# Kernel optimization log

Measured on AMD Instinct MI355X. Metric: run time of the kernel, lower is better.

## Reference

```python
import math
import jax, jax.numpy as jnp
from jax import lax
import numpy as np

D_MODEL = 1024
BATCH = 8
SEQ = 2048
DEPTH = 4

CTX_LEN = 256
GRID_W = 64
N_EVEN = (DEPTH + 1) // 2
N_ODD = DEPTH // 2

A_HEADS = 4
A_DQK = 64
A_DV = 2 * A_DQK
A_WIDTH = A_HEADS * A_DV
B_HEADS = 4
B_DK = 64
B_DV = 128
B_WIDTH = B_HEADS * B_DV
B_GATE_RANK = 16
B_GATE_NORM = 16.0
C_HEADS = 8
C_DH = D_MODEL // C_HEADS
C_WIDTH = C_HEADS * C_DH

CHUNK = 64
Q_BLOCK = 128
ROPE_BASE = 10000.0
EPS = 1e-6
D_FF = ((8 * D_MODEL + 3 * 256 - 1) // (3 * 256)) * 256

EVEN_SIZES = (2 * A_HEADS * A_DQK, 2 * A_HEADS * A_DQK, A_WIDTH,
              B_HEADS * B_DK, B_HEADS * B_DK, B_WIDTH, B_WIDTH, 2 * B_GATE_RANK)
EVEN_COLS = sum(EVEN_SIZES)
EVEN_SPLITS = tuple(int(s) for s in np.cumsum(EVEN_SIZES)[:-1])
ODD_COLS = 5 * C_WIDTH


F32 = jnp.float32


def rms_norm(x, gain):
    xf = x.astype(F32)
    y = xf * lax.rsqrt(jnp.mean(xf * xf, axis=-1, keepdims=True) + EPS)
    return (y * gain.astype(F32)).astype(x.dtype)


def axial_rope_tables(rows):
    row_ids = jnp.repeat(jnp.arange(rows), GRID_W).astype(F32)
    col_ids = jnp.tile(jnp.arange(GRID_W), rows).astype(F32)
    n_axis = A_DQK // 2
    inv = ROPE_BASE ** (-jnp.arange(0, n_axis, 2, dtype=F32) / n_axis)
    ang = jnp.concatenate([row_ids[:, None] * inv, col_ids[:, None] * inv], axis=-1)
    return jnp.cos(ang), jnp.sin(ang)


def apply_axial_rope(x, cos, sin):
    def rot(u, cs, sn):
        cs = cs[:, None, None, :]
        sn = sn[:, None, None, :]
        u1, u2 = jnp.split(u, 2, axis=-1)
        return jnp.concatenate([u1 * cs - u2 * sn, u2 * cs + u1 * sn], axis=-1)
    xr, xc = jnp.split(x, 2, axis=-1)
    cr, cc = jnp.split(cos, 2, axis=-1)
    sr, sc = jnp.split(sin, 2, axis=-1)
    return jnp.concatenate([rot(xr, cr, sr), rot(xc, cc, sc)], axis=-1).astype(x.dtype)


def diff_attend(q, k, v, lam):
    s = jnp.einsum('bqhcd,bkhcd->bhcqk', q, k).astype(F32) * (A_DQK ** -0.5)
    p = jax.nn.softmax(s, axis=-1)
    a = (p[:, :, 0] - lam * p[:, :, 1]).astype(v.dtype)
    return jnp.einsum('bhqk,bkhe->bqhe', a, v)


def chunked_gated_scan(q, k, v, logf, s0):
    Bn, L, H, _ = q.shape
    dv = v.shape[-1]
    n = L // CHUNK

    def to_chunks(a):
        return jnp.moveaxis(a.reshape(Bn, n, CHUNK, H, a.shape[-1]), 1, 0)

    mask = jnp.tril(jnp.ones((CHUNK, CHUNK), dtype=bool))[None, :, :, None, None]

    def step(S, inp):
        qc, kc, vc, gc = inp
        qf, kf, vf = qc.astype(F32), kc.astype(F32), vc.astype(F32)
        b = jnp.cumsum(gc.astype(F32), axis=1)
        o_inter = jnp.einsum('bthd,bhde->bthe', qf * jnp.exp(b), S)
        rel = b[:, :, None] - b[:, None, :]
        dec = jnp.exp(jnp.where(mask, rel, -jnp.inf))
        att = jnp.einsum('bthd,bshd,btshd->bhts', qf, kf, dec)
        o_intra = jnp.einsum('bhts,bshe->bthe', att, vf)
        b_last = b[:, -1]
        k_dec = kf * jnp.exp(b_last[:, None] - b)
        S_new = jnp.exp(b_last)[..., None] * S + jnp.einsum('bshd,bshe->bhde', k_dec, vf)
        return S_new, (o_inter + o_intra).astype(v.dtype)

    S, o = lax.scan(step, s0.astype(F32), (to_chunks(q), to_chunks(k), to_chunks(v), to_chunks(logf)))
    return jnp.moveaxis(o, 0, 1).reshape(Bn, L, H, dv), S


def bidir_scan(qc, kfc, gfc, kbc, gbc, vc, ql, kfl, gfl, kbl, gbl, vl, need_ctx):
    Bn, _, H, dk = qc.shape
    s0 = jnp.zeros((Bn, H, dk, vc.shape[-1]), F32)
    fl = lambda a: jnp.flip(a, axis=1)
    oc_f, sc_f = chunked_gated_scan(qc, kfc, vc, gfc, s0)
    ol_f, _ = chunked_gated_scan(ql, kfl, vl, gfl, sc_f)
    oc_b, sc_b = chunked_gated_scan(fl(qc), fl(kbc), fl(vc), fl(gbc), s0)
    ol_b, _ = chunked_gated_scan(fl(ql), fl(kbl), fl(vl), fl(gbl), sc_b)
    ol = ol_f + fl(ol_b)
    oc = oc_f + fl(oc_b) if need_ctx else None
    return oc, ol


def prep_even(p, qk_gain, w_gate_up, b_gate_up):
    Bn, L = p.shape[:2]
    aq, ak, av, bq, bk, bv, bg, blr = jnp.split(p, EVEN_SPLITS, axis=-1)
    aq = rms_norm(aq.reshape(Bn, L, A_HEADS, 2, A_DQK), qk_gain[0])
    ak = rms_norm(ak.reshape(Bn, L, A_HEADS, 2, A_DQK), qk_gain[1])
    av = av.reshape(Bn, L, A_HEADS, A_DV)
    bq = bq.reshape(Bn, L, B_HEADS, B_DK) * (B_DK ** -0.5)
    bk = bk.reshape(Bn, L, B_HEADS, B_DK)
    bv = bv.reshape(Bn, L, B_HEADS, B_DV)
    lr_f, lr_b = jnp.split(blr, 2, axis=-1)
    gk_f = (jax.nn.log_sigmoid((lr_f @ w_gate_up[0] + b_gate_up[0]).astype(F32)) / B_GATE_NORM).reshape(Bn, L, B_HEADS, B_DK)
    gk_b = (jax.nn.log_sigmoid((lr_b @ w_gate_up[1] + b_gate_up[1]).astype(F32)) / B_GATE_NORM).reshape(Bn, L, B_HEADS, B_DK)
    return aq, ak, av, (bq, bk, gk_f, bk, gk_b, bv), bg


def even_mixer(pc, pl, rope_cos, rope_sin, qk_gain, lam, sub_gain, lambda_init,
               w_gate_up, b_gate_up, gla_gain, need_ctx):
    qc, kc, vc, bc, bgc = prep_even(pc, qk_gain, w_gate_up, b_gate_up)
    ql, kl, vl, bl, bgl = prep_even(pl, qk_gain, w_gate_up, b_gate_up)
    ql = apply_axial_rope(ql, rope_cos, rope_sin)
    kl = apply_axial_rope(kl, rope_cos, rope_sin)
    k_all = jnp.concatenate([kc, kl], axis=1)
    v_all = jnp.concatenate([vc, vl], axis=1)
    Bn, T = ql.shape[:2]
    nb = T // Q_BLOCK
    q_blocks = jnp.moveaxis(ql.reshape(Bn, nb, Q_BLOCK, A_HEADS, 2, A_DQK), 1, 0)
    o_blocks = lax.map(lambda qb: diff_attend(qb, k_all, v_all, lam), q_blocks)
    oa_l = jnp.moveaxis(o_blocks, 0, 1).reshape(Bn, T, A_HEADS, A_DV)

    def post_a(o):
        return (rms_norm(o, sub_gain) * (1.0 - lambda_init)).reshape(o.shape[0], o.shape[1], A_WIDTH)

    def post_b(o, g):
        return (rms_norm(o, gla_gain) * jax.nn.silu(g).reshape(o.shape)).reshape(o.shape[0], o.shape[1], B_WIDTH)

    ob_c, ob_l = bidir_scan(*bc, *bl, need_ctx)
    ol = jnp.concatenate([post_a(oa_l), post_b(ob_l, bgl)], axis=-1)
    oc = None
    if need_ctx:
        oa_c = diff_attend(qc, kc, vc, lam)
        oc = jnp.concatenate([post_a(oa_c), post_b(ob_c, bgc)], axis=-1)
    return oc, ol


def prep_odd(p, lb_f, lb_b):
    Bn, L = p.shape[:2]
    hd = lambda a: a.reshape(Bn, L, C_HEADS, C_DH)
    q, ff, fb, i, g = jnp.split(p, 5, axis=-1)
    q = hd(jax.nn.silu(q)) * (C_DH ** -0.5)
    f_f = lb_f + (1.0 - lb_f) * jax.nn.sigmoid(ff.astype(F32))
    f_b = lb_b + (1.0 - lb_b) * jax.nn.sigmoid(fb.astype(F32))
    return (q, hd(1.0 - f_f), hd(jnp.log(f_f)), hd(1.0 - f_b), hd(jnp.log(f_b)), hd(i)), g


def odd_mixer(pc, pl, lb_f, lb_b, out_gain, need_ctx):
    sc, gc = prep_odd(pc, lb_f, lb_b)
    sl, gl = prep_odd(pl, lb_f, lb_b)
    oc, ol = bidir_scan(*sc, *sl, need_ctx)

    def post(o, g):
        return (rms_norm(o, out_gain) * jax.nn.silu(g).reshape(o.shape)).reshape(o.shape[0], o.shape[1], C_WIDTH)

    return (post(oc, gc) if need_ctx else None), post(ol, gl)


def swiglu(h, w_in, w_out):
    gate, up = jnp.split(h @ w_in, 2, axis=-1)
    return (jax.nn.silu(gate) * up) @ w_out


def setup_inputs(seed: int = 0) -> dict:
    key = jax.random.key(seed)
    ks = jax.random.split(key, 24)
    D = D_MODEL
    nrm = lambda k, shape, scale: jax.random.normal(k, shape, jnp.float32) * scale
    return {
        "x": nrm(ks[0], (BATCH, SEQ, D), 1.0),
        "c": nrm(ks[1], (BATCH, D), 1.0),
        "ctx": nrm(ks[2], (BATCH, CTX_LEN, D), 1.0),
        "c_ctx": nrm(ks[3], (D,), 1.0),
        "w_ada": nrm(ks[4], (DEPTH, D, 6 * D), 0.5 * D ** -0.5),
        "b_ada": nrm(ks[5], (DEPTH, 6 * D), 0.02),
        "norm1_gain": 1.0 + nrm(ks[6], (DEPTH, D), 0.02),
        "norm2_gain": 1.0 + nrm(ks[7], (DEPTH, D), 0.02),
        "w_in_even": nrm(ks[8], (N_EVEN, D, EVEN_COLS), D ** -0.5),
        "qk_gain_a": 1.0 + nrm(ks[9], (N_EVEN, 2, A_DQK), 0.02),
        "lambda_a": nrm(ks[10], (N_EVEN, 4, A_DQK), 0.1),
        "subln_gain_a": 1.0 + nrm(ks[11], (N_EVEN, A_DV), 0.02),
        "w_gate_up_b": nrm(ks[12], (N_EVEN, 2, B_GATE_RANK, B_HEADS * B_DK), B_GATE_RANK ** -0.5),
        "b_gate_up_b": nrm(ks[13], (N_EVEN, 2, B_HEADS * B_DK), 0.01),
        "onorm_gain_b": 1.0 + nrm(ks[14], (N_EVEN, B_DV), 0.02),
        "w_out_even": nrm(ks[15], (N_EVEN, A_WIDTH + B_WIDTH, D), (A_WIDTH + B_WIDTH) ** -0.5),
        "w_in_odd": nrm(ks[16], (N_ODD, D, ODD_COLS), D ** -0.5),
        "lb_raw_c": nrm(ks[17], (2, DEPTH, C_WIDTH), 0.5),
        "onorm_gain_c": 1.0 + nrm(ks[18], (N_ODD, C_DH), 0.02),
        "w_out_odd": nrm(ks[19], (N_ODD, C_WIDTH, D), C_WIDTH ** -0.5),
        "w_ffn_in": nrm(ks[20], (DEPTH, D, 2 * D_FF), D ** -0.5),
        "w_ffn_out": nrm(ks[21], (DEPTH, D_FF, D), D_FF ** -0.5),
    }


def reference(x, c, ctx, c_ctx, w_ada, b_ada, norm1_gain, norm2_gain, w_in_even, qk_gain_a,
              lambda_a, subln_gain_a, w_gate_up_b, b_gate_up_b, onorm_gain_b, w_out_even,
              w_in_odd, lb_raw_c, onorm_gain_c, w_out_odd, w_ffn_in, w_ffn_out):
    rows = x.shape[1] // GRID_W
    rope_cos, rope_sin = axial_rope_tables(rows)
    lb_p = jax.nn.softmax(lb_raw_c.astype(F32), axis=1)
    lower_bounds = jnp.cumsum(lb_p, axis=1) - lb_p[:, :1]
    z = ctx
# ... rest of the reference not shown
```

## Files before the change

kernel.hip:

```cpp
#include <hip/hip_runtime.h>
#include <hip/hip_cooperative_groups.h>
#include <cstdio>
namespace cg = cooperative_groups;

#ifndef DYNQ
#define DYNQ 1
#endif
#ifndef EXP1
#define EXP1 0
#endif
#ifndef EXP2
#define EXP2 0
#endif
#ifndef DBL_MASK
#define DBL_MASK 0
#endif
#ifndef ONE_LAUNCH
#define ONE_LAUNCH 1
#endif

typedef unsigned short bf16_t;
typedef short bf16x8 __attribute__((ext_vector_type(8)));
typedef short s16x4 __attribute__((ext_vector_type(4)));
typedef float f32x4 __attribute__((ext_vector_type(4)));
typedef float f32x16 __attribute__((ext_vector_type(16)));
#define DI __device__ __forceinline__

__device__ const float ROPE_CS[64][16] = {
  {1.00000000e+00f,1.00000000e+00f,1.00000000e+00f,1.00000000e+00f,1.00000000e+00f,1.00000000e+00f,1.00000000e+00f,1.00000000e+00f,1.00000000e+00f,1.00000000e+00f,1.00000000e+00f,1.00000000e+00f,1.00000000e+00f,1.00000000e+00f,1.00000000e+00f,1.00000000e+00f},
  {5.40302277e-01f,8.46009135e-01f,9.50415254e-01f,9.84230220e-01f,9.95004177e-01f,9.98419285e-01f,9.99500036e-01f,9.99841869e-01f,9.99949992e-01f,9.99984205e-01f,9.99994993e-01f,9.99998391e-01f,9.99999523e-01f,9.99999821e-01f,9.99999940e-01f,1.00000000e+00f},
  {-4.16146845e-01f,4.31462824e-01f,8.06578398e-01f,9.37418282e-01f,9.80066597e-01f,9.93682086e-01f,9.98000681e-01f,9.99367595e-01f,9.99800026e-01f,9.99936759e-01f,9.99979973e-01f,9.99993682e-01f,9.99997973e-01f,9.99999344e-01f,9.99999821e-01f,9.99999940e-01f},
  {-9.89992499e-01f,-1.15966164e-01f,5.82753658e-01f,8.61040652e-01f,9.55336511e-01f,9.85803485e-01f,9.95503366e-01f,9.98577297e-01f,9.99550045e-01f,9.99857724e-01f,9.99954998e-01f,9.99985754e-01f,9.99995530e-01f,9.99998569e-01f,9.99999523e-01f,9.99999881e-01f},
  {-6.53643608e-01f,-6.27679706e-01f,3.01137477e-01f,7.57506192e-01f,9.21060979e-01f,9.74808276e-01f,9.92010653e-01f,9.97471273e-01f,9.99200106e-01f,9.99747038e-01f,9.99920011e-01f,9.99974728e-01f,9.99992013e-01f,9.99997497e-01f,9.99999225e-01f,9.99999762e-01f},
  {2.83662200e-01f,-9.46079254e-01f,-1.03423381e-02f,6.30080283e-01f,8.77582550e-01f,9.60731268e-01f,9.87526000e-01f,9.96049762e-01f,9.98750269e-01f,9.99604762e-01f,9.99875009e-01f,9.99960482e-01f,9.99987483e-01f,9.99996066e-01f,9.99998748e-01f,9.99999583e-01f},
  {9.60170269e-01f,-9.73103702e-01f,-3.20796400e-01f,4.82782036e-01f,8.25335622e-01f,9.43616986e-01f,9.82053936e-01f,9.94313300e-01f,9.98200536e-01f,9.99430835e-01f,9.99819994e-01f,9.99943078e-01f,9.99981999e-01f,9.99994338e-01f,9.99998212e-01f,9.99999404e-01f},
  {7.53902256e-01f,-7.00429797e-01f,-5.99437475e-01f,3.20257008e-01f,7.64842212e-01f,9.23519433e-01f,9.75599885e-01f,9.92262423e-01f,9.97551024e-01f,9.99225318e-01f,9.99755025e-01f,9.99922514e-01f,9.99975502e-01f,9.99992251e-01f,9.99997556e-01f,9.99999225e-01f},
  {-1.45500034e-01f,-2.12036446e-01f,-8.18632424e-01f,1.47631213e-01f,6.96706712e-01f,9.00502324e-01f,9.68170285e-01f,9.89897788e-01f,9.96801734e-01f,9.98988271e-01f,9.99680042e-01f,9.99898791e-01f,9.99967992e-01f,9.99989867e-01f,9.99996781e-01f,9.99998987e-01f},
  {-9.11130250e-01f,3.41660261e-01f,-9.56644177e-01f,-2.96507962e-02f,6.21609926e-01f,8.74638259e-01f,9.59772646e-01f,9.87220109e-01f,9.95952725e-01f,9.98719573e-01f,9.99595046e-01f,9.99871910e-01f,9.99959528e-01f,9.99987185e-01f,9.99995947e-01f,9.99998748e-01f},
  {-8.39071512e-01f,7.90131867e-01f,-9.99786079e-01f,-2.05997631e-01f,5.40302277e-01f,8.46009135e-01f,9.50415313e-01f,9.84230220e-01f,9.95004177e-01f,9.98419285e-01f,9.99500036e-01f,9.99841869e-01f,9.99949992e-01f,9.99984205e-01f,9.99994993e-01f,9.99998391e-01f},
  {4.42569796e-03f,9.95257378e-01f,-9.43779767e-01f,-3.75847399e-01f,4.53596085e-01f,8.14705312e-01f,9.40107584e-01f,9.80929136e-01f,9.93956089e-01f,9.98087406e-01f,9.99395072e-01f,9.99808669e-01f,9.99939501e-01f,9.99980867e-01f,9.99993920e-01f,9.99998093e-01f},
  {8.43853951e-01f,8.93861592e-01f,-7.94179380e-01f,-5.33843040e-01f,3.62357706e-01f,7.80825913e-01f,9.28859890e-01f,9.77317870e-01f,9.92808640e-01f,9.97723997e-01f,9.99280095e-01f,9.99772310e-01f,9.99927998e-01f,9.99977231e-01f,9.99992788e-01f,9.99997735e-01f},
  {9.07446802e-01f,5.17172873e-01f,-5.65820515e-01f,-6.75001681e-01f,2.67498761e-01f,7.44477987e-01f,9.16683376e-01f,9.73397553e-01f,9.91561890e-01f,9.97329056e-01f,9.99155104e-01f,9.99732792e-01f,9.99915481e-01f,9.99973297e-01f,9.99991536e-01f,9.99997318e-01f},
  {1.36737213e-01f,-1.87961515e-02f,-2.81349480e-01f,-7.94870913e-01f,1.69967160e-01f,7.05776393e-01f,9.03590262e-01f,9.69169438e-01f,9.90216017e-01f,9.96902585e-01f,9.99020159e-01f,9.99690115e-01f,9.99902010e-01f,9.99969006e-01f,9.99990225e-01f,9.99996901e-01f},
  {-7.59687901e-01f,-5.48975468e-01f,3.10223512e-02f,-8.89670432e-01f,7.07371980e-02f,6.64843500e-01f,8.89593601e-01f,9.64634836e-01f,9.88771081e-01f,9.96444523e-01f,9.98875201e-01f,9.99644279e-01f,9.99887526e-01f,9.99964416e-01f,9.99988735e-01f,9.99996424e-01f},
  {-9.57659483e-01f,-9.10081089e-01f,3.40318173e-01f,-9.56410050e-01f,-2.91995462e-02f,6.21808827e-01f,8.74707460e-01f,9.59795177e-01f,9.87227261e-01f,9.95954990e-01f,9.98720288e-01f,9.99595284e-01f,9.99872029e-01f,9.99959528e-01f,9.99987185e-01f,9.99995947e-01f},
// ... 151 lines not shown
  float* ts = (float*)smem_raw;
  const int tid = TID();
  const int nkt = K >> 6;
  const int kt = tile % nkt, nt = tile / nkt;
  const int k0 = kt << 6, n0 = nt << 6;
#pragma unroll
  for (int i = 0; i < 2; ++i) {
    const int idx = tid + i * NTHR;
    const int kr = idx >> 4, c4 = idx & 15;
    const int n = n0 + 4 * c4;
    float4 v = make_float4(0.f, 0.f, 0.f, 0.f);
    if (n < N) v = *(const float4*)(src + (size_t)(k0 + kr) * N + n);
    float* t = ts + kr * 65 + 4 * c4;
    t[0] = v.x; t[1] = v.y; t[2] = v.z; t[3] = v.w;
  }
  __syncthreads();
  {
    const int nrow = tid >> 3, kq = tid & 7;
    float f[8];
#pragma unroll
    for (int j = 0; j < 8; ++j) f[j] = ts[(kq * 8 + j) * 65 + nrow];
    int n = n0 + nrow;
    int orow = n;
    if (mode == 1) { const int up = n >= DFF ? 1 : 0; const int j = n - up * DFF; orow = (j >> 7) * 256 + up * 128 + (j & 127); }
    uint4 o;
    o.x = pack2(f[0], f[1]); o.y = pack2(f[2], f[3]); o.z = pack2(f[4], f[5]); o.w = pack2(f[6], f[7]);
    *(uint4*)(dst + (size_t)orow * K + k0 + kq * 8) = o;
  }
  __syncthreads();
}

__device__ void phase_init(const Params& p) {
  const int tid = TID(), nb = gridDim.x, bid = blockIdx.x;
  if (bid == 0 && tid < 16) p.ctr[tid] = 0u;
  {
    const float4* xs = (const float4*)p.x; float4* xo = (float4*)p.out;
    const size_t n4 = (size_t)ML * D / 4;
    for (size_t i = (size_t)bid * NTHR + tid; i < n4; i += (size_t)nb * NTHR) xo[i] = xs[i];
    const float4* cs = (const float4*)p.ctx; float4* zo = (float4*)p.Z;
    const size_t m4 = (size_t)MC * D / 4;
    for (size_t i = (size_t)bid * NTHR + tid; i < m4; i += (size_t)nb * NTHR) zo[i] = cs[i];
  }
  {
    const int T0 = 2 * 16 * 52, T1 = T0 + 2 * 16 * 80, T2 = T1 + 2 * 256, T3 = T2 + 2 * 256, T4 = T3 + 4 * 16 * 88, T5 = T4 + 4 * 44 * 16;
    for (int it = bid; it < T5; it += nb) {
      if (it < T0) { const int j = it / 832, t = it % 832; convert_tile(p.w_in_even + (size_t)j * 1024 * 3104, 1024, 3104, p.wt_in_even + (size_t)j * LDP_E * 1024, 0, t); }
      else if (it < T1) { const int q = it - T0; const int j = q / 1280, t = q % 1280; convert_tile(p.w_in_odd + (size_t)j * 1024 * 5120, 1024, 5120, p.wt_in_odd + (size_t)j * 5120 * 1024, 0, t); }
      else if (it < T2) { const int q = it - T1; const int j = q / 256, t = q % 256; convert_tile(p.w_out_even + (size_t)j * 1024 * 1024, 1024, 1024, p.wt_out_even + (size_t)j * 1024 * 1024, 0, t); }
      else if (it < T3) { const int q = it - T2; const int j = q / 256, t = q % 256; convert_tile(p.w_out_odd + (size_t)j * 1024 * 1024, 1024, 1024, p.wt_out_odd + (size_t)j * 1024 * 1024, 0, t); }
      else if (it < T4) { const int q = it - T3; const int j = q / 1408, t = q % 1408; convert_tile(p.w_ffn_in + (size_t)j * 1024 * 5632, 1024, 5632, p.wt_ffn_in + (size_t)j * 5632 * 1024, 1, t); }
      else { const int q = it - T4; const int j = q / 704, t = q % 704; convert_tile(p.w_ffn_out + (size_t)j * DFF * 1024, DFF, 1024, p.wt_ffn_out + (size_t)j * 1024 * DFF, 0, t); }
    }
  }
  {
    float* sc = (float*)smem_raw;
    float* part = sc + 9 * 1024;
    __syncthreads();
    for (int i = tid; i < 9 * 1024; i += NTHR) {
      const int m = i >> 10, k = i & 1023;
      const float v = m < 8 ? p.c[m * 1024 + k] : p.c_ctx[k];
      sc[i] = siluf(v);
    }
    __syncthreads();
    for (int it = bid; it < 4 * 96; it += nb) {
      const int l = it / 96, n0 = (it % 96) * 64;
      const int col4 = tid & 15, ks = tid >> 4;
      float acc[9][4];
#pragma unroll
      for (int m = 0; m < 9; ++m) { acc[m][0] = 0.f; acc[m][1] = 0.f; acc[m][2] = 0.f; acc[m][3] = 0.f; }
      const float* wp = p.w_ada + (size_t)l * 1024 * 6144 + n0 + 4 * col4;
      for (int kk = 0; kk < 32; ++kk) {
        const int k = ks * 32 + kk;
        const float4 w = *(const float4*)(wp + (size_t)k * 6144);
#pragma unroll
        for (int m = 0; m < 9; ++m) { const float s = sc[m * 1024 + k]; acc[m][0] += s * w.x; acc[m][1] += s * w.y; acc[m][2] += s * w.z; acc[m][3] += s * w.w; }
      }
#pragma unroll
      for (int m = 0; m < 9; ++m) {
        float* pp = part + (ks * 9 + m) * 64 + 4 * col4;
        pp[0] = acc[m][0]; pp[1] = acc[m][1]; pp[2] = acc[m][2]; pp[3] = acc[m][3];
      }
      __syncthreads();
      for (int i = tid; i < 9 * 64; i += NTHR) {
        const int m = i >> 6, cc = i & 63;
        float s = p.b_ada[l * 6144 + n0 + cc];
        for (int q = 0; q < 32; ++q) s += part[(q * 9 + m) * 64 + cc];
        p.mod[((size_t)l * 9 + m) * 6144 + n0 + cc] = s;
      }
      __syncthreads();
    }
  }
}

__device__ void phase_norm(const Params& p, int l, int which, int nrows, bf16_t* __restrict__ H) {
  const int wave = TID() >> 6, lane = TID() & 63;
  const float* gain = (which == 0 ? p.n1g : p.n2g) + l * 1024;
  const int sh_idx = which == 0 ? 0 : 3, sc_idx = which == 0 ? 1 : 4;
  for (int row = blockIdx.x * 8 + wave; row < nrows; row += gridDim.x * 8) {
    const float* xr = row < ML ? p.out + (size_t)row * D : p.Z + (size_t)(row - ML) * D;
    const int midx = row < ML ? (row >> 11) : 8;
    const float* md = p.mod + ((size_t)l * 9 + midx) * 6144;
    float4 v[4];
    float ss = 0.f;
#pragma unroll
    for (int i = 0; i < 4; ++i) { v[i] = *(const float4*)(xr + i * 256 + lane * 4); ss += v[i].x * v[i].x + v[i].y * v[i].y + v[i].z * v[i].z + v[i].w * v[i].w; }
    ss = wave_sum(ss);
    const float r = rsqrtf(ss * (1.f / 1024.f) + EPSN);
#pragma unroll
    for (int i = 0; i < 4; ++i) {
      const int col = i * 256 + lane * 4;
      const float4 g = *(const float4*)(gain + col);
      const float4 sh = *(const float4*)(md + sh_idx * 1024 + col);
      const float4 sc = *(const float4*)(md + sc_idx * 1024 + col);
      const float y0 = v[i].x * r * g.x * (1.f + sc.x) + sh.x;
      const float y1 = v[i].y * r * g.y * (1.f + sc.y) + sh.y;
      const float y2 = v[i].z * r * g.z * (1.f + sc.z) + sh.z;
      const float y3 = v[i].w * r * g.w * (1.f + sc.w) + sh.w;
      uint2 o; o.x = pack2(y0, y1); o.y = pack2(y2, y3);
      *(uint2*)(H + (size_t)row * D + col) = o;
    }
  }
}

#define LAS __attribute__((address_space(3)))
constexpr int BM = 256, BK = 64, HALF = 128, HTB = HALF * BK * 2, NXCD = 8, WGM = 8;
DI int lds_byte(int r, int c) { const int st = (r >> 4) * 2 + (c >> 5), rr = r & 15, cc = c & 31, ob = rr * 64 + cc * 2; return st * 1024 + (ob ^ (((ob >> 9) & 1) << 5)); }
DI void stage_rc(int b, int& R, int& C) { const int st = b / 1024, sb = b % 1024, swz = sb ^ (((sb >> 9) & 1) << 5); R = (st >> 1) * 16 + swz / 64; C = (st & 1) * 32 + (swz % 64) / 2; }

struct Unit { int pm, pn; };
struct TileOrder {
  int nM, nN, nwg, G, c;
  DI void init(int M, int N) { nM = M / BM; nN = N / BM; nwg = nM * nN; G = gridDim.x; c = blockIdx.x; }
  DI bool next(int i, Unit& u) const {
    const long L = (long)i * G + c; if (L >= nwg) return false;
    int wgid = (int)L; { const int q = nwg / NXCD, r = nwg % NXCD, xcd = wgid % NXCD, off = wgid / NXCD; wgid = (xcd < r ? xcd * (q + 1) : r * (q + 1) + (xcd - r) * q) + off; }
    const int nig = WGM * nN, gid = wgid / nig, fm = gid * WGM, gsz = (nM - fm) < WGM ? (nM - fm) : WGM;
    u.pm = fm + ((wgid % nig) % gsz); u.pn = (wgid % nig) / gsz; return true;
  }
};

enum { EPI_P = 0, EPI_RES = 1, EPI_SWIGLU = 2 };
struct EpiArgs { bf16_t* outb; int ld; float* xl; float* xz; const float* gate; };

template <int EPI>
DI void gemm_epilogue(const f32x4 (&acc)[2][2][4][2], const Unit& u, int wr, int wc, int fr, int fq, const EpiArgs& ea) {
  const int brow = u.pm * BM, bcol = u.pn * BM;
#pragma unroll
  for (int ai = 0; ai < 2; ++ai)
#pragma unroll
    for (int m = 0; m < 4; ++m) {
      const int row = brow + ai * HALF + wr * 64 + m * 16 + fr;
      if (EPI == EPI_P) {
#pragma unroll
        for (int bj = 0; bj < 2; ++bj)
#pragma unroll
          for (int n = 0; n < 2; ++n) {
            const int col = bcol + bj * HALF + wc * 32 + n * 16 + 4 * fq;
            const f32x4 a = acc[ai][bj][m][n];
            uint2 o; o.x = pack2(a[0], a[1]); o.y = pack2(a[2], a[3]);
            *(uint2*)(ea.outb + (size_t)row * ea.ld + col) = o;
          }
      } else if (EPI == EPI_RES) {
        float* xr = row < ML ? ea.xl + (size_t)row * D : ea.xz + (size_t)(row - ML) * D;
        const int midx = row < ML ? (row >> 11) : 8;
        const float* g = ea.gate + (size_t)midx * 6144;
#pragma unroll
        for (int bj = 0; bj < 2; ++bj)
#pragma unroll
          for (int n = 0; n < 2; ++n) {
            const int col = bcol + bj * HALF + wc * 32 + n * 16 + 4 * fq;
            const f32x4 a = acc[ai][bj][m][n];
            float4 xv = *(float4*)(xr + col);
            const float4 gv = *(const float4*)(g + col);
            xv.x += gv.x * a[0]; xv.y += gv.y * a[1]; xv.z += gv.z * a[2]; xv.w += gv.w * a[3];
            *(float4*)(xr + col) = xv;
          }
      } else {
#pragma unroll
        for (int n = 0; n < 2; ++n) {
          const int col = u.pn * HALF + wc * 32 + n * 16 + 4 * fq;
          const f32x4 g = acc[ai][0][m][n], up = acc[ai][1][m][n];
          uint2 o; o.x = pack2(siluf(g[0]) * up[0], siluf(g[1]) * up[1]); o.y = pack2(siluf(g[2]) * up[2], siluf(g[3]) * up[3]);
          *(uint2*)(ea.outb + (size_t)row * ea.ld + col) = o;
        }
      }
    }
}

template <int EPI>
DI void gemm_phase(const bf16_t* __restrict__ Ag, const bf16_t* __restrict__ Btg, int M, int N, int K, const EpiArgs ea) {
  LAS unsigned char* lds = (LAS unsigned char*)smem_raw;
  TileOrder S; S.init(M, N);
  const int tid = TID(), wid = __builtin_amdgcn_readfirstlane(tid >> 6), lane = tid & 63, wr = wid >> 2, wc = wid & 3, fr = lane & 15, fq = lane >> 4;
  const int nt = K / BK;
  unsigned voffA[2];
#pragma unroll
  for (int i = 0; i < 2; ++i) { int R, C; stage_rc(tid * 16 + i * 8192, R, C); voffA[i] = (unsigned)(R * K + C) * 2u; }
  const size_t kstep = (size_t)(BK * 2);
  const size_t hstep = (size_t)HALF * K * 2;
  const size_t tstep = 2 * hstep;
  const unsigned ldsw = (unsigned)wid * 1024u;
  const int aoff = lds_byte(wr * 64 + fr, fq * 8), boff = lds_byte(wc * 32 + fr, fq * 8);
#define G_SA(b, h) (((b) * 2 + (h)) * HTB)
#define G_SB(b, h) ((4 + (b) * 2 + (h)) * HTB)
#define G_STAGE(bufoff, gbase) do { _Pragma("unroll") for (int _i = 0; _i < 2; ++_i) \
    __builtin_amdgcn_global_load_lds((const unsigned*)((const char*)(gbase) + voffA[_i]), (LAS unsigned*)(lds + (bufoff) + ldsw + _i * 8192), 16, 0, 0); } while (0)
#define G_LDA(dst, b, h) do { _Pragma("unroll") for (int m = 0; m < 4; ++m) _Pragma("unroll") for (int k = 0; k < 2; ++k) dst[m][k] = *(const LAS bf16x8*)(lds + G_SA(b, h) + aoff + m * 2048 + k * 1024); } while (0)
#define G_LDB(dst, b, h) do { _Pragma("unroll") for (int n = 0; n < 2; ++n) _Pragma("unroll") for (int k = 0; k < 2; ++k) dst[n][k] = *(const LAS bf16x8*)(lds + G_SB(b, h) + boff + n * 2048 + k * 1024); } while (0)
#define G_MMA(ai, bj, At_, Bt_) do { __builtin_amdgcn_s_setprio(1); _Pragma("unroll") for (int m = 0; m < 4; ++m) _Pragma("unroll") for (int n = 0; n < 2; ++n) _Pragma("unroll") for (int k = 0; k < 2; ++k) \
    acc[ai][bj][m][n] = __builtin_amdgcn_mfma_f32_16x16x32_bf16(Bt_[n][k], At_[m][k], acc[ai][bj][m][n], 0, 0, 0); __builtin_amdgcn_s_setprio(0); } while (0)
#define G_WAIT_V(n) asm volatile("s_waitcnt vmcnt(" #n ")" ::: "memory")
#define G_WAIT_L(n) asm volatile("s_waitcnt lgkmcnt(" #n ")" ::: "memory")
#define G_BAR __builtin_amdgcn_s_barrier()
#define G_SCHED __builtin_amdgcn_sched_barrier(0)
  Unit cur, nxt; int ui = 0;
  if (S.next(0, cur)) {
    f32x4 acc[2][2][4][2];
#pragma unroll
    for (int a = 0; a < 2; ++a)
#pragma unroll
      for (int b = 0; b < 2; ++b)
#pragma unroll
        for (int m = 0; m < 4; ++m)
#pragma unroll
          for (int n = 0; n < 2; ++n) acc[a][b][m][n] = (f32x4){0.f, 0.f, 0.f, 0.f};
    bf16x8 At[4][2], B0[2][2], B1[2][2];
    const char* cA = (const char*)Ag + (size_t)cur.pm * tstep; const char* cB = (const char*)Btg + (size_t)cur.pn * tstep;
    G_STAGE(G_SB(0, 0), cB); G_STAGE(G_SA(0, 0), cA); G_STAGE(G_SB(0, 1), cB + hstep); G_STAGE(G_SA(0, 1), cA + hstep);
    if (wr == 1) G_BAR;
    G_WAIT_V(4); G_BAR;
    G_STAGE(G_SB(1, 0), cB + kstep); G_STAGE(G_SA(1, 0), cA + kstep); G_STAGE(G_SB(1, 1), cB + hstep + kstep);
    G_WAIT_V(6); G_BAR;
    for (;;) {
      const bool has_next = S.next(ui + 1, nxt);
      const char* nA = has_next ? (const char*)Ag + (size_t)nxt.pm * tstep : cA; const char* nB = has_next ? (const char*)Btg + (size_t)nxt.pn * tstep : cB;
      for (int t = 0; t < nt; t += 2) {
        const bool last = (t == nt - 2);
        const char* a1 = cA + (size_t)(t + 1) * kstep;
        const char* a2 = last ? nA : cA + (size_t)(t + 2) * kstep; const char* b2 = last ? nB : cB + (size_t)(t + 2) * kstep;
        const char* a3 = a2 + kstep; const char* b3 = b2 + kstep;
        G_LDB(B0, 0, 0); G_SCHED; G_LDA(At, 0, 0); G_STAGE(G_SA(1, 1), a1 + hstep);
        G_WAIT_L(8); G_BAR; G_WAIT_L(0); G_MMA(0, 0, At, B0); G_BAR; G_SCHED;
        G_LDB(B1, 0, 1); G_STAGE(G_SB(0, 0), b2);
        G_BAR; G_WAIT_L(0); G_MMA(0, 1, At, B1); G_BAR;
        G_LDA(At, 0, 1); G_STAGE(G_SA(0, 0), a2);
        G_BAR; G_WAIT_L(0); G_MMA(1, 0, At, B0); G_BAR; G_SCHED;
        G_STAGE(G_SB(0, 1), b2 + hstep);
        G_WAIT_V(6); G_BAR; G_MMA(1, 1, At, B1); G_BAR;
        G_LDB(B0, 1, 0); G_SCHED; G_LDA(At, 1, 0); G_STAGE(G_SA(0, 1), a2 + hstep);
        G_WAIT_L(8); G_BAR; G_WAIT_L(0); G_MMA(0, 0, At, B0); G_BAR; G_SCHED;
        G_LDB(B1, 1, 1); G_STAGE(G_SB(1, 0), b3);
        G_BAR; G_WAIT_L(0); G_MMA(0, 1, At, B1); G_BAR;
        G_LDA(At, 1, 1); G_STAGE(G_SA(1, 0), a3);
        G_BAR; G_WAIT_L(0); G_MMA(1, 0, At, B0); G_BAR; G_SCHED;
        G_STAGE(G_SB(1, 1), b3 + hstep);
        G_WAIT_V(6); G_BAR; G_MMA(1, 1, At, B1); G_BAR;
      }
      gemm_epilogue<EPI>(acc, cur, wr, wc, fr, fq, ea);
      if (!has_next) break;
#pragma unroll
      for (int a = 0; a < 2; ++a)
#pragma unroll
        for (int b = 0; b < 2; ++b)
#pragma unroll
          for (int m = 0; m < 4; ++m)
#pragma unroll
            for (int n = 0; n < 2; ++n) acc[a][b][m][n] = (f32x4){0.f, 0.f, 0.f, 0.f};
      cur = nxt; cA = nA; cB = nB; ++ui;
    }
    G_WAIT_V(0);
    if (wr == 0) G_BAR;
    G_BAR;
  }
#undef G_SA
#undef G_SB
#undef G_STAGE
#undef G_LDA
#undef G_LDB
#undef G_MMA
}

__device__ void phase_prep_even(const Params& p, int j) {
  const int wave = TID() >> 6, lane = TID() & 63, tid = TID();
  const float qscale = 0.125f * 1.44269504088896f;
  const float gq = p.qk_gain[j * 128 + lane], gk = p.qk_gain[j * 128 + 64 + lane];
  for (int row = blockIdx.x * 8 + wave; row < MT; row += gridDim.x * 8) {
    bf16_t* pr = p.P + (size_t)row * LDP_E;
    const bool lat = row < ML;
    const int t = row & 2047;
    const int pos = (lane < 32) ? (t >> 6) : (t & 63);
    const float cs = ROPE_CS[pos][lane & 15], sn = ROPE_SN[pos][lane & 15];
// ... 472 lines not shown
    for (int h = 0; h < 8; ++h) {
      a[h] = *(const unsigned*)(r1 + h * 128 + 2 * lane);
      bq[h] = *(const unsigned*)(r2 + h * 128 + 2 * lane);
      gg[h] = *(const unsigned*)(pg + h * 128 + 2 * lane);
    }
    unsigned o[8];
#pragma unroll
    for (int h = 0; h < 8; ++h) {
      const float y0 = bf2f((bf16_t)(a[h] & 0xffff)) + bf2f((bf16_t)(bq[h] & 0xffff));
      const float y1 = bf2f((bf16_t)(a[h] >> 16)) + bf2f((bf16_t)(bq[h] >> 16));
      const float rb = rsqrtf(wave_sum(y0 * y0 + y1 * y1) * (1.f / 128.f) + EPSN);
      const float q0 = bf2f((bf16_t)(gg[h] & 0xffff)), q1 = bf2f((bf16_t)(gg[h] >> 16));
      o[h] = pack2(y0 * rb * g0 * siluf(q0), y1 * rb * g1 * siluf(q1));
    }
#pragma unroll
    for (int h = 0; h < 8; ++h) *(unsigned*)(r1 + h * 128 + 2 * lane) = o[h];
  }
}

constexpr int NPHASE = 1 + 4 * 9;
#ifndef GEMM_INL
#define GEMM_INL
#endif
__device__ GEMM_INL void gemm_call_p(const bf16_t* A, const bf16_t* Bt, int M, int N, int K, EpiArgs ea) { gemm_phase<EPI_P>(A, Bt, M, N, K, ea); }
__device__ GEMM_INL void gemm_call_res(const bf16_t* A, const bf16_t* Bt, int M, int N, int K, EpiArgs ea) { gemm_phase<EPI_RES>(A, Bt, M, N, K, ea); }
__device__ GEMM_INL void gemm_call_sw(const bf16_t* A, const bf16_t* Bt, int M, int N, int K, EpiArgs ea) { gemm_phase<EPI_SWIGLU>(A, Bt, M, N, K, ea); }

__device__ void run_phase(const Params& p, int ph) {
  if (ph == 0) { phase_init(p); return; }
  const int l = (ph - 1) / 9, s = (ph - 1) % 9, j = l >> 1;
  const bool even = (l & 1) == 0;
  const int mrows = l < 3 ? MT : ML;
  const float* modl = p.mod + (size_t)l * 9 * 6144;
  if (s == 1 || s == 5 || s == 8) {
    if (s == 1) {
      EpiArgs ea{p.P, even ? LDP_E : LDP_O, nullptr, nullptr, nullptr};
      const bf16_t* Bt = even ? p.wt_in_even + (size_t)j * LDP_E * 1024 : p.wt_in_odd + (size_t)j * LDP_O * 1024;
      gemm_call_p(p.R1, Bt, MT, even ? LDP_E : LDP_O, 1024, ea);
    } else {
      EpiArgs ea{nullptr, 0, p.out, p.Z, modl + (s == 5 ? 2 : 5) * 1024};
      const bf16_t* A = s == 5 ? p.R1 : p.P;
      const bf16_t* Bt = s == 5 ? (even ? p.wt_out_even : p.wt_out_odd) + (size_t)j * 1024 * 1024 : p.wt_ffn_out + (size_t)l * 1024 * DFF;
      gemm_call_res(A, Bt, mrows, 1024, s == 5 ? 1024 : DFF, ea);
    }
    return;
  }
  switch (s) {
    case 0: phase_norm(p, l, 0, MT, p.R1); break;
    case 2: if (even) phase_prep_even(p, j); break;
    case 3: {
      if (even) {
#if DYNQ
        int* qs = (int*)(smem_raw + LDS_BYTES - 16);
        for (;;) {
          __syncthreads();
          if (TID() == 0) *qs = (int)atomicAdd(p.ctr + l, 1u);
          __syncthreads();
          const int it = *qs;
          if (it >= 64 + 576) break;
          if (it < 64) scan2_item<0>(p, l, it); else attn_item(p, it - 64);
        }
#else
#if EXP1
        for (int it = blockIdx.x; it < 256 + 576; it += gridDim.x) { if (it < 256) scan_item<0>(p, l, it); else attn_item(p, it - 256); }
#else
        for (int it = blockIdx.x; it < 64 + 576; it += gridDim.x) { if (it < 64) scan2_item<0>(p, l, it); else attn_item(p, it - 64); }
#endif
#endif
      } else {
        for (int it = blockIdx.x; it < 128; it += gridDim.x) scan2_item<1>(p, l, it);
      }
    } break;
    case 4: if (even) phase_post_even(p, l); else phase_post_odd(p, l); break;
    case 6: phase_norm(p, l, 1, mrows, p.R2); break;
    case 7: {
      EpiArgs ea{p.P, DFF, nullptr, nullptr, nullptr};
      gemm_call_sw(p.R2, p.wt_ffn_in + (size_t)l * 5632 * 1024, mrows, 5632, 1024, ea);
    } break;
  }
}

__global__ void __launch_bounds__(NTHR, 2) mega_kernel(Params p, int ph0, int ph1) {
  cg::grid_group grid = cg::this_grid();
  for (int ph = ph0; ph < ph1; ++ph) {
#if DBL_MASK
    { const int s_ = ph == 0 ? 9 : (ph - 1) % 9; const int nrep = ((DBL_MASK >> s_) & 1) ? 2 : 1; for (int rep = 0; rep < nrep; ++rep) run_phase(p, ph); }
#else
    run_phase(p, ph);
#endif
    if (ph + 1 < ph1) grid.sync();
  }
}

extern "C" void kernel_launch(void* const* d_in, const int* in_sizes, int n_in, void* d_out, int out_size, void* d_ws, size_t ws_size, hipStream_t stream) {
  constexpr size_t kDynLds = LDS_BYTES;
  static int grid_blocks = 0;
  if (!grid_blocks) {
    hipFuncSetAttribute((const void*)mega_kernel, hipFuncAttributeMaxDynamicSharedMemorySize, (int)kDynLds);
    int dev = 0, cus = 0, per_cu = 0;
    hipGetDevice(&dev);
    hipDeviceGetAttribute(&cus, hipDeviceAttributeMultiprocessorCount, dev);
    hipOccupancyMaxActiveBlocksPerMultiprocessor(&per_cu, mega_kernel, NTHR, kDynLds);
    if (per_cu < 1) per_cu = 1;
    grid_blocks = cus * per_cu;
  }
  Params p{};
  const float* const* in = (const float* const*)d_in;
  p.x = in[0]; p.c = in[1]; p.ctx = in[2]; p.c_ctx = in[3]; p.w_ada = in[4]; p.b_ada = in[5]; p.n1g = in[6]; p.n2g = in[7];
  p.w_in_even = in[8]; p.qk_gain = in[9]; p.lambda_a = in[10]; p.subln = in[11]; p.w_gate_up = in[12]; p.b_gate_up = in[13];
  p.onorm_b = in[14]; p.w_out_even = in[15]; p.w_in_odd = in[16]; p.lb_raw = in[17]; p.onorm_c = in[18]; p.w_out_odd = in[19];
  p.w_ffn_in = in[20]; p.w_ffn_out = in[21];
  p.out = (float*)d_out;
  char* w = (char*)d_ws;
  size_t off = 0;
  auto take = [&](size_t bytes) { char* r = w + off; off += (bytes + 255) & ~(size_t)255; return r; };
  p.wt_in_even = (bf16_t*)take((size_t)2 * LDP_E * 1024 * 2);
  p.wt_in_odd = (bf16_t*)take((size_t)2 * LDP_O * 1024 * 2);
  p.wt_out_even = (bf16_t*)take((size_t)2 * 1024 * 1024 * 2);
  p.wt_out_odd = (bf16_t*)take((size_t)2 * 1024 * 1024 * 2);
  p.wt_ffn_in = (bf16_t*)take((size_t)4 * 5632 * 1024 * 2);
  p.wt_ffn_out = (bf16_t*)take((size_t)4 * 1024 * DFF * 2);
  p.Z = (float*)take((size_t)MC * D * 4);
  p.mod = (float*)take((size_t)4 * 9 * 6144 * 4);
// ... 21 lines not shown
```

Measured before the change: 4.935 ms.

## Split-K the context-row residual GEMM tiles and fold partials into the next norm

Residual GEMMs now compute the full-sequence latent tiles whole, while the leftover context-row tiles are split along K into eight partial units. Each partial writes to an fp32 slab, and the following norm phase sums the slab, applies the gate and writes the result back to Z. The aim is to fill the tail of the GEMM phase on the grid. The change also drops the grid sync after the empty odd-layer prep phase and adds an optional custom atomic grid barrier, which is off by default. The cost is extra slab traffic and more reduction work in the norm phase.

```diff
diff --git a/kernel.hip b/kernel.hip
--- a/kernel.hip
+++ b/kernel.hip
@@ -11,6 +11,12 @@
 #endif
 #ifndef EXP2
 #define EXP2 0
+#endif
+#ifndef EXTRA_SYNC
+#define EXTRA_SYNC 0
+#endif
+#ifndef CUSTOM_BAR
+#define CUSTOM_BAR 0
 #endif
 #ifndef DBL_MASK
 #define DBL_MASK 0
@@ -228,7 +234,7 @@
 
 __device__ void phase_init(const Params& p) {
   const int tid = TID(), nb = gridDim.x, bid = blockIdx.x;
-  if (bid == 0 && tid < 16) p.ctr[tid] = 0u;
+  if (bid == 0 && tid < 64) p.ctr[tid] = 0u;
   {
     const float4* xs = (const float4*)p.x; float4* xo = (float4*)p.out;
     const size_t n4 = (size_t)ML * D / 4;
@@ -288,7 +294,7 @@
   }
 }
 
-__device__ void phase_norm(const Params& p, int l, int which, int nrows, bf16_t* __restrict__ H) {
+__device__ void phase_norm(const Params& p, int l, int which, int nrows, bf16_t* __restrict__ H, const float* fold_gate, const float* slab) {
   const int wave = TID() >> 6, lane = TID() & 63;
   const float* gain = (which == 0 ? p.n1g : p.n2g) + l * 1024;
   const int sh_idx = which == 0 ? 0 : 3, sc_idx = which == 0 ? 1 : 4;
@@ -299,7 +305,22 @@
     float4 v[4];
     float ss = 0.f;
 #pragma unroll
-    for (int i = 0; i < 4; ++i) { v[i] = *(const float4*)(xr + i * 256 + lane * 4); ss += v[i].x * v[i].x + v[i].y * v[i].y + v[i].z * v[i].z + v[i].w * v[i].w; }
+    for (int i = 0; i < 4; ++i) v[i] = *(const float4*)(xr + i * 256 + lane * 4);
+    if (fold_gate != nullptr && row >= ML) {
+      float* zw = p.Z + (size_t)(row - ML) * D;
+#pragma unroll
+      for (int i = 0; i < 4; ++i) {
+        const int col = i * 256 + lane * 4;
+        float4 s = make_float4(0.f, 0.f, 0.f, 0.f);
+#pragma unroll
+        for (int pc = 0; pc < 8; ++pc) { const float4 t = *(const float4*)(slab + ((size_t)pc * MC + (row - ML)) * D + col); s.x += t.x; s.y += t.y; s.z += t.z; s.w += t.w; }
+        const float4 g = *(const float4*)(fold_gate + col);
+        v[i].x += g.x * s.x; v[i].y += g.y * s.y; v[i].z += g.z * s.z; v[i].w += g.w * s.w;
+        *(float4*)(zw + col) = v[i];
+      }
+    }
+#pragma unroll
+    for (int i = 0; i < 4; ++i) ss += v[i].x * v[i].x + v[i].y * v[i].y + v[i].z * v[i].z + v[i].w * v[i].w;
     ss = wave_sum(ss);
     const float r = rsqrtf(ss * (1.f / 1024.f) + EPSN);
 #pragma unroll
@@ -323,22 +344,33 @@
 DI int lds_byte(int r, int c) { const int st = (r >> 4) * 2 + (c >> 5), rr = r & 15, cc = c & 31, ob = rr * 64 + cc * 2; return st * 1024 + (ob ^ (((ob >> 9) & 1) << 5)); }
 DI void stage_rc(int b, int& R, int& C) { const int st = b / 1024, sb = b % 1024, swz = sb ^ (((sb >> 9) & 1) << 5); R = (st >> 1) * 16 + swz / 64; C = (st & 1) * 32 + (swz % 64) / 2; }
 
-struct Unit { int pm, pn; };
+struct Unit { int pm, pn, k0, nk, part; };
 struct TileOrder {
-  int nM, nN, nwg, G, c;
-  DI void init(int M, int N) { nM = M / BM; nN = N / BM; nwg = nM * nN; G = gridDim.x; c = blockIdx.x; }
+  int nM, nN, nwg, G, c, ntk, nwhole, nMw;
+  DI void init(int M, int N, int K, bool split) {
+    nM = M / BM; nN = N / BM; nwg = nM * nN; G = gridDim.x; c = blockIdx.x; ntk = K / BK;
+    nMw = (split && M == MT) ? ML / BM : nM; nwhole = nMw * nN;
+  }
   DI bool next(int i, Unit& u) const {
-    const long L = (long)i * G + c; if (L >= nwg) return false;
-    int wgid = (int)L; { const int q = nwg / NXCD, r = nwg % NXCD, xcd = wgid % NXCD, off = wgid / NXCD; wgid = (xcd < r ? xcd * (q + 1) : r * (q + 1) + (xcd - r) * q) + off; }
-    const int nig = WGM * nN, gid = wgid / nig, fm = gid * WGM, gsz = (nM - fm) < WGM ? (nM - fm) : WGM;
+    const long L = (long)i * G + c;
+    if (L >= nwhole) {
+      const long q = L - nwhole; const int tile = (int)(q >> 3); if (tile >= nwg - nwhole) return false;
+      const int pc = (int)(q & 7);
+      const int base = (ntk >> 4) << 1, extra = (ntk - 8 * base) >> 1;
+      u.nk = base + (pc < extra ? 2 : 0); u.k0 = pc * base + 2 * (pc < extra ? pc : extra); u.part = 1 + pc;
+      u.pm = nMw + tile / nN; u.pn = tile % nN; return true;
+    }
+    u.k0 = 0; u.nk = ntk; u.part = 0;
+    int wgid = (int)L; { const int q = nwhole / NXCD, r = nwhole % NXCD, xcd = wgid % NXCD, off = wgid / NXCD; wgid = (xcd < r ? xcd * (q + 1) : r * (q + 1) + (xcd - r) * q) + off; }
+    const int nig = WGM * nN, gid = wgid / nig, fm = gid * WGM, gsz = (nMw - fm) < WGM ? (nMw - fm) : WGM;
     u.pm = fm + ((wgid % nig) % gsz); u.pn = (wgid % nig) / gsz; return true;
   }
 };
 
 enum { EPI_P = 0, EPI_RES = 1, EPI_SWIGLU = 2 };
-struct EpiArgs { bf16_t* outb; int ld; float* xl; float* xz; const float* gate; };
-
-template <int EPI>
+struct EpiArgs { bf16_t* outb; int ld; float* xl; float* xz; const float* gate; float* slab; };
+
+template <int EPI, bool PART>
 DI void gemm_epilogue(const f32x4 (&acc)[2][2][4][2], const Unit& u, int wr, int wc, int fr, int fq, const EpiArgs& ea) {
   const int brow = u.pm * BM, bcol = u.pn * BM;
 #pragma unroll
@@ -366,10 +398,14 @@
           for (int n = 0; n < 2; ++n) {
             const int col = bcol + bj * HALF + wc * 32 + n * 16 + 4 * fq;
             const f32x4 a = acc[ai][bj][m][n];
-            float4 xv = *(float4*)(xr + col);
-            const float4 gv = *(const float4*)(g + col);
-            xv.x += gv.x * a[0]; xv.y += gv.y * a[1]; xv.z += gv.z * a[2]; xv.w += gv.w * a[3];
-            *(float4*)(xr + col) = xv;
+            if (PART) {
+              *(float4*)(ea.slab + ((size_t)(u.part - 1) * MC + (row - ML)) * D + col) = make_float4(a[0], a[1], a[2], a[3]);
+            } else {
+              const float4 gv = *(const float4*)(g + col);
+              float4 xv = *(float4*)(xr + col);
+              xv.x += gv.x * a[0]; xv.y += gv.y * a[1]; xv.z += gv.z * a[2]; xv.w += gv.w * a[3];
+              *(float4*)(xr + col) = xv;
+            }
           }
       } else {
 #pragma unroll
@@ -386,9 +422,8 @@
 template <int EPI>
 DI void gemm_phase(const bf16_t* __restrict__ Ag, const bf16_t* __restrict__ Btg, int M, int N, int K, const EpiArgs ea) {
   LAS unsigned char* lds = (LAS unsigned char*)smem_raw;
-  TileOrder S; S.init(M, N);
+  TileOrder S; S.init(M, N, K, EPI == EPI_RES);
   const int tid = TID(), wid = __builtin_amdgcn_readfirstlane(tid >> 6), lane = tid & 63, wr = wid >> 2, wc = wid & 3, fr = lane & 15, fq = lane >> 4;
-  const int nt = K / BK;
   unsigned voffA[2];
 #pragma unroll
   for (int i = 0; i < 2; ++i) { int R, C; stage_rc(tid * 16 + i * 8192, R, C); voffA[i] = (unsigned)(R * K + C) * 2u; }
@@ -421,7 +456,7 @@
 #pragma unroll
           for (int n = 0; n < 2; ++n) acc[a][b][m][n] = (f32x4){0.f, 0.f, 0.f, 0.f};
     bf16x8 At[4][2], B0[2][2], B1[2][2];
-    const char* cA = (const char*)Ag + (size_t)cur.pm * tstep; const char* cB = (const char*)Btg + (size_t)cur.pn * tstep;
+    const char* cA = (const char*)Ag + (size_t)cur.pm * tstep + (size_t)cur.k0 * kstep; const char* cB = (const char*)Btg + (size_t)cur.pn * tstep + (size_t)cur.k0 * kstep;
     G_STAGE(G_SB(0, 0), cB); G_STAGE(G_SA(0, 0), cA); G_STAGE(G_SB(0, 1), cB + hstep); G_STAGE(G_SA(0, 1), cA + hstep);
     if (wr == 1) G_BAR;
     G_WAIT_V(4); G_BAR;
@@ -429,7 +464,8 @@
     G_WAIT_V(6); G_BAR;
     for (;;) {
       const bool has_next = S.next(ui + 1, nxt);
-      const char* nA = has_next ? (const char*)Ag + (size_t)nxt.pm * tstep : cA; const char* nB = has_next ? (const char*)Btg + (size_t)nxt.pn * tstep : cB;
+      const char* nA = has_next ? (const char*)Ag + (size_t)nxt.pm * tstep + (size_t)nxt.k0 * kstep : cA; const char* nB = has_next ? (const char*)Btg + (size_t)nxt.pn * tstep + (size_t)nxt.k0 * kstep : cB;
+      const int nt = cur.nk;
       for (int t = 0; t < nt; t += 2) {
         const bool last = (t == nt - 2);
         const char* a1 = cA + (size_t)(t + 1) * kstep;
@@ -452,7 +488,7 @@
         G_STAGE(G_SB(1, 1), b3 + hstep);
         G_WAIT_V(6); G_BAR; G_MMA(1, 1, At, B1); G_BAR;
       }
-      gemm_epilogue<EPI>(acc, cur, wr, wc, fr, fq, ea);
+      if (EPI == EPI_RES && cur.part) gemm_epilogue<EPI, true>(acc, cur, wr, wc, fr, fq, ea); else gemm_epilogue<EPI, false>(acc, cur, wr, wc, fr, fq, ea);
       if (!has_next) break;
 #pragma unroll
       for (int a = 0; a < 2; ++a)
@@ -991,13 +1027,14 @@
   const bool even = (l & 1) == 0;
   const int mrows = l < 3 ? MT : ML;
   const float* modl = p.mod + (size_t)l * 9 * 6144;
+  float* slab = (float*)(p.P + (size_t)56 * 1024 * 1024);
   if (s == 1 || s == 5 || s == 8) {
     if (s == 1) {
-      EpiArgs ea{p.P, even ? LDP_E : LDP_O, nullptr, nullptr, nullptr};
+      EpiArgs ea{p.P, even ? LDP_E : LDP_O, nullptr, nullptr, nullptr, nullptr};
       const bf16_t* Bt = even ? p.wt_in_even + (size_t)j * LDP_E * 1024 : p.wt_in_odd + (size_t)j * LDP_O * 1024;
       gemm_call_p(p.R1, Bt, MT, even ? LDP_E : LDP_O, 1024, ea);
     } else {
-      EpiArgs ea{nullptr, 0, p.out, p.Z, modl + (s == 5 ? 2 : 5) * 1024};
+      EpiArgs ea{nullptr, 0, p.out, p.Z, modl + (s == 5 ? 2 : 5) * 1024, slab};
       const bf16_t* A = s == 5 ? p.R1 : p.P;
       const bf16_t* Bt = s == 5 ? (even ? p.wt_out_even : p.wt_out_odd) + (size_t)j * 1024 * 1024 : p.wt_ffn_out + (size_t)l * 1024 * DFF;
       gemm_call_res(A, Bt, mrows, 1024, s == 5 ? 1024 : DFF, ea);
@@ -1005,7 +1042,7 @@
     return;
   }
   switch (s) {
-    case 0: phase_norm(p, l, 0, MT, p.R1); break;
+    case 0: phase_norm(p, l, 0, MT, p.R1, l > 0 ? p.mod + ((size_t)(l - 1) * 9 + 8) * 6144 + 5 * 1024 : nullptr, slab); break;
     case 2: if (even) phase_prep_even(p, j); break;
     case 3: {
       if (even) {
@@ -1031,23 +1068,46 @@
       }
     } break;
     case 4: if (even) phase_post_even(p, l); else phase_post_odd(p, l); break;
-    case 6: phase_norm(p, l, 1, mrows, p.R2); break;
+    case 6: phase_norm(p, l, 1, mrows, p.R2, l < 3 ? modl + (size_t)8 * 6144 + 2 * 1024 : nullptr, slab); break;
     case 7: {
-      EpiArgs ea{p.P, DFF, nullptr, nullptr, nullptr};
+      EpiArgs ea{p.P, DFF, nullptr, nullptr, nullptr, nullptr};
       gemm_call_sw(p.R2, p.wt_ffn_in + (size_t)l * 5632 * 1024, mrows, 5632, 1024, ea);
     } break;
   }
 }
 
+DI void grid_barrier(unsigned* ctr, unsigned target) {
+  asm volatile("s_waitcnt vmcnt(0)" ::: "memory");
+  __syncthreads();
+  if (threadIdx.x == 0) {
+    __builtin_amdgcn_fence(__ATOMIC_RELEASE, "agent");
+    asm volatile("s_waitcnt vmcnt(0)" ::: "memory");
+    __hip_atomic_fetch_add(ctr, 1u, __ATOMIC_RELAXED, __HIP_MEMORY_SCOPE_AGENT);
+    unsigned spins = 0;
+    while (__hip_atomic_load(ctr, __ATOMIC_RELAXED, __HIP_MEMORY_SCOPE_AGENT) < target) { __builtin_amdgcn_s_sleep(1); if (++spins > (1u << 24)) break; }
+  }
+  __syncthreads();
+  __builtin_amdgcn_fence(__ATOMIC_ACQUIRE, "agent");
+  asm volatile("s_waitcnt vmcnt(0)" ::: "memory");
+}
+
 __global__ void __launch_bounds__(NTHR, 2) mega_kernel(Params p, int ph0, int ph1) {
   cg::grid_group grid = cg::this_grid();
+  unsigned nbar = 0;
   for (int ph = ph0; ph < ph1; ++ph) {
 #if DBL_MASK
     { const int s_ = ph == 0 ? 9 : (ph - 1) % 9; const int nrep = ((DBL_MASK >> s_) & 1) ? 2 : 1; for (int rep = 0; rep < nrep; ++rep) run_phase(p, ph); }
 #else
     run_phase(p, ph);
 #endif
-    if (ph + 1 < ph1) grid.sync();
+    if (ph + 1 < ph1) {
+      if (ph > 0) { const int s_ = (ph - 1) % 9, l_ = (ph - 1) / 9; if (s_ == 2 && (l_ & 1)) continue; }
+#if CUSTOM_BAR
+      if (ph == 0) grid.sync(); else { ++nbar; grid_barrier(p.ctr + 32, nbar * gridDim.x); }
+#else
+      grid.sync();
+#endif
+    }
   }
 }
 
```

After: 4.858 ms. About the same (-1.6%).
